# Kernel tuning notes

Measured on AMD Instinct MI355X. Metric: run time of the kernel, lower is better.

The kernel has to match this reference:

```python
"""Hybrid bidirectional encoder trunk: DEPTH post-norm (DeepNorm) layers run on two request groups with shared weights.

Per layer: half-step SwiGLU FFN -> parallel token mixers [windowed GQA with sink | dilated mixture attention | memory cross-attention]
merged by per-channel sigmoid gates + one output projection -> half-step SwiGLU FFN. Each sublayer: x <- LN(alpha*x + f(x)).
Inputs: x_prompt (BATCH, SEQ, D_MODEL), x_sample (DEC_BATCH, DEC_SEQ, D_MODEL), mem_prompt (BATCH, 256, D_MODEL),
mem_sample (DEC_BATCH, 256, D_MODEL), per-layer weights stacked on a leading DEPTH axis.
Outputs: (y_prompt (BATCH, SEQ, D_MODEL), y_sample (DEC_BATCH, DEC_SEQ, D_MODEL)).
"""
import jax, jax.numpy as jnp
from jax import lax
import numpy as np

D_MODEL = 1024
BATCH = 16
SEQ = 2048
DEPTH = 2
DEC_BATCH = 4
DEC_SEQ = 8192

HEAD_DIM = 64
A_HEADS = 8
A_KV_HEADS = 2
A_GROUP = A_HEADS // A_KV_HEADS
A_RADIUS = 128
B_HEADS = 8
B_CONFIGS = ((128, 1), (512, 4), (2048, 16))
M_HEADS = 4
M_HEAD_DIM = 128
N_MEM = 256
N_BRANCH = 3
BRANCH_WIDTH = 512
D_FF = 2816
LN_EPS = 1e-5
ALPHA = (2 * DEPTH) ** 0.25
BETA = (8 * DEPTH) ** -0.25
NEG_INF = -1e30

QA_COLS = A_HEADS * HEAD_DIM
KVA_COLS = 2 * A_KV_HEADS * HEAD_DIM
QKVB_COLS = 3 * B_HEADS * HEAD_DIM
QM_COLS = M_HEADS * M_HEAD_DIM
GATE_COLS = N_BRANCH * D_MODEL
IN_COLS = QA_COLS + KVA_COLS + QKVB_COLS + QM_COLS + GATE_COLS


def _alibi_slopes(n):
    return jnp.asarray(2.0 ** (-8.0 * np.arange(1, n + 1) / n), dtype=jnp.float32)


def _layer_norm(x, g, b):
    xf = x.astype(jnp.float32)
    mu = xf.mean(-1, keepdims=True)
    var = jnp.square(xf - mu).mean(-1, keepdims=True)
    return ((xf - mu) * lax.rsqrt(var + LN_EPS) * g.astype(jnp.float32) + b.astype(jnp.float32)).astype(x.dtype)


def _swiglu(x, w_in, w_out):
    gate, up = jnp.split(x @ w_in, 2, axis=-1)
    return (jax.nn.silu(gate) * up) @ w_out


def _banded_attention(q, k, v, radius, slopes, dist_scale, sink=None):
    """q: (B, L, Hkv, G, dh); k, v: (B, L, Hkv, dh). Query t attends keys s with |t-s| <= radius.
    ALiBi bias -slope * dist_scale * |t-s|; optional per-head sink logit (Hkv, G) in the denominator.
    Returns out (B, L, Hkv, G, dh) float32 and lse = log sum_s exp(score) (B, L, Hkv, G)."""
    bsz, length, n_kv, grp, dh = q.shape
    blk = radius
    nb = -(-length // blk)
    pad = nb * blk - length
    qb = jnp.pad(q, ((0, 0), (0, pad), (0, 0), (0, 0), (0, 0))).reshape(bsz, nb, blk, n_kv, grp, dh)

    def _blocks(t):
        tp = jnp.pad(t, ((0, 0), (blk, pad + blk), (0, 0), (0, 0))).reshape(bsz, nb + 2, blk, n_kv, dh)
        return jnp.concatenate([tp[:, :-2], tp[:, 1:-1], tp[:, 2:]], axis=2)

    kb, vb = _blocks(k), _blocks(v)
    s = jnp.einsum('bnqhgd,bnkhd->bnhgqk', qb, kb, preferred_element_type=jnp.float32) * (dh ** -0.5)
    qi = jnp.arange(blk)[:, None]
    ki = jnp.arange(3 * blk)[None, :]
    rel = ki - blk - qi
    dist = jnp.abs(rel).astype(jnp.float32) * dist_scale
    key_pos = jnp.arange(nb)[:, None, None] * blk - blk + ki[None]
    valid = (jnp.abs(rel)[None] <= radius) & (key_pos >= 0) & (key_pos < length)
    s = s - slopes[:, :, None, None] * dist
    s = jnp.where(valid[None, :, None, None], s, NEG_INF)
    m = s.max(-1)
    if sink is not None:
        m = jnp.maximum(m, sink[:, :, None])
    p = jnp.exp(s - m[..., None])
    denom = p.sum(-1)
    total = denom + jnp.exp(sink[:, :, None] - m) if sink is not None else denom
    o = jnp.einsum('bnhgqk,bnkhd->bnqhgd', p, vb.astype(jnp.float32))
    o = o / total.transpose(0, 1, 4, 2, 3)[..., None]
    o = o.reshape(bsz, nb * blk, n_kv, grp, dh)[:, :length]
    lse = (m + jnp.log(denom)).transpose(0, 1, 4, 2, 3).reshape(bsz, nb * blk, n_kv, grp)[:, :length]
    return o, lse


def _dilated_attention(q, k, v, slopes):
    """LongNet-style mixture of dilations, centred. q, k, v: (B, S, H, dh) -> (B, S, H, dh) float32."""
    bsz, seq, nh, dh = q.shape
    outs, lses = [], []
    for window, dil in B_CONFIGS:
        radius = window // (2 * dil)
        sub_len = seq // dil

        def _sub(t):
            return t.reshape(bsz, sub_len, dil, nh, dh).transpose(0, 2, 1, 3, 4).reshape(bsz * dil, sub_len, nh, dh)

        o, lse = _banded_attention(_sub(q)[:, :, :, None], _sub(k), _sub(v), radius, slopes[:, None], dil)
        outs.append(o.reshape(bsz, dil, sub_len, nh, dh).transpose(0, 2, 1, 3, 4).reshape(bsz, seq, nh, dh))
        lses.append(lse.reshape(bsz, dil, sub_len, nh).transpose(0, 2, 1, 3).reshape(bsz, seq, nh))
    w = jax.nn.softmax(jnp.stack(lses), axis=0)
    return jnp.einsum('cbsh,cbshd->bshd', w, jnp.stack(outs))


def _memory_attention(q, mem, w_mem_kv):
    """q: (B, S, M_HEADS, M_HEAD_DIM); mem: (B, N_MEM, D) -> (B, S, M_HEADS, M_HEAD_DIM) float32."""
    bsz, n_mem, _ = mem.shape
    km, vm = jnp.split(mem @ w_mem_kv, 2, axis=-1)
    km = km.reshape(bsz, n_mem, M_HEADS, M_HEAD_DIM)
    vm = vm.reshape(bsz, n_mem, M_HEADS, M_HEAD_DIM)
    s = jnp.einsum('bshd,bmhd->bhsm', q, km, preferred_element_type=jnp.float32) * (M_HEAD_DIM ** -0.5)
    p = jax.nn.softmax(s, axis=-1)
    return jnp.einsum('bhsm,bmhd->bshd', p, vm.astype(jnp.float32))


def _token_mix(x, mem, w_in, w_mem_kv, sink_a, w_branch, w_out):
    bsz, seq, _ = x.shape
    h = x @ w_in
    q_a, kv_a, qkv_b, q_m, gates = jnp.split(
        h, [QA_COLS, QA_COLS + KVA_COLS, QA_COLS + KVA_COLS + QKVB_COLS, QA_COLS + KVA_COLS + QKVB_COLS + QM_COLS], axis=-1)
    k_a, v_a = jnp.split(kv_a.reshape(bsz, seq, 2, A_KV_HEADS, HEAD_DIM), 2, axis=2)
    o_a, _ = _banded_attention(q_a.reshape(bsz, seq, A_KV_HEADS, A_GROUP, HEAD_DIM), k_a[:, :, 0], v_a[:, :, 0], A_RADIUS,
                               _alibi_slopes(A_HEADS).reshape(A_KV_HEADS, A_GROUP), 1,
                               sink=sink_a.astype(jnp.float32).reshape(A_KV_HEADS, A_GROUP))
    qkv_b = qkv_b.reshape(bsz, seq, 3, B_HEADS, HEAD_DIM)
    o_b = _dilated_attention(qkv_b[:, :, 0], qkv_b[:, :, 1], qkv_b[:, :, 2], _alibi_slopes(B_HEADS))
    o_m = _memory_attention(q_m.reshape(bsz, seq, M_HEADS, M_HEAD_DIM), mem, w_mem_kv)
    branches = jnp.stack([o_a.reshape(bsz, seq, BRANCH_WIDTH), o_b.reshape(bsz, seq, BRANCH_WIDTH),
                          o_m.reshape(bsz, seq, BRANCH_WIDTH)], axis=2).astype(x.dtype)
    proj = jnp.einsum('bsie,ied->bsid', branches, w_branch)
    g = jax.nn.sigmoid(gates).reshape(bsz, seq, N_BRANCH, D_MODEL)
    return (g * proj).sum(axis=2) @ w_out


def setup_inputs(seed: int = 0) -> dict:
    key = jax.random.key(seed)
    ks = jax.random.split(key, 20)
    f32 = jnp.float32

    def nrm(k, shape, scale):
        return jax.random.normal(k, shape, f32) * scale

    return {
        "x_prompt": nrm(ks[0], (BATCH, SEQ, D_MODEL), 1.0),
        "x_sample": nrm(ks[1], (DEC_BATCH, DEC_SEQ, D_MODEL), 1.0),
        "mem_prompt": nrm(ks[2], (BATCH, N_MEM, D_MODEL), 1.0),
        "mem_sample": nrm(ks[3], (DEC_BATCH, N_MEM, D_MODEL), 1.0),
        "ffn1_w_in": nrm(ks[4], (DEPTH, D_MODEL, 2 * D_FF), D_MODEL ** -0.5),
        "ffn1_w_out": nrm(ks[5], (DEPTH, D_FF, D_MODEL), BETA * D_FF ** -0.5),
        "ln1_g": 1.0 + nrm(ks[6], (DEPTH, D_MODEL), 0.02),
        "ln1_b": nrm(ks[7], (DEPTH, D_MODEL), 0.02),
        "w_in": nrm(ks[8], (DEPTH, D_MODEL, IN_COLS), D_MODEL ** -0.5),
        "w_mem_kv": nrm(ks[9], (DEPTH, D_MODEL, 2 * QM_COLS), D_MODEL ** -0.5),
        "sink_a": nrm(ks[10], (DEPTH, A_HEADS), 1.0),
        "w_branch": nrm(ks[11], (DEPTH, N_BRANCH, BRANCH_WIDTH, D_MODEL), BRANCH_WIDTH ** -0.5),
        "w_out": nrm(ks[12], (DEPTH, D_MODEL, D_MODEL), BETA * D_MODEL ** -0.5),
        "ln2_g": 1.0 + nrm(ks[13], (DEPTH, D_MODEL), 0.02),
        "ln2_b": nrm(ks[14], (DEPTH, D_MODEL), 0.02),
        "ffn2_w_in": nrm(ks[15], (DEPTH, D_MODEL, 2 * D_FF), D_MODEL ** -0.5),
        "ffn2_w_out": nrm(ks[16], (DEPTH, D_FF, D_MODEL), BETA * D_FF ** -0.5),
        "ln3_g": 1.0 + nrm(ks[17], (DEPTH, D_MODEL), 0.02),
        "ln3_b": nrm(ks[18], (DEPTH, D_MODEL), 0.02),
    }


def reference(x_prompt, x_sample, mem_prompt, mem_sample, ffn1_w_in, ffn1_w_out, ln1_g, ln1_b, w_in, w_mem_kv,
              sink_a, w_branch, w_out, ln2_g, ln2_b, ffn2_w_in, ffn2_w_out, ln3_g, ln3_b):
    def trunk(x, mem):
        for l in range(DEPTH):
            x = _layer_norm(ALPHA * x + 0.5 * _swiglu(x, ffn1_w_in[l], ffn1_w_out[l]), ln1_g[l], ln1_b[l])
            x = _layer_norm(ALPHA * x + _token_mix(x, mem, w_in[l], w_mem_kv[l], sink_a[l], w_branch[l], w_out[l]),
                            ln2_g[l], ln2_b[l])
            x = _layer_norm(ALPHA * x + 0.5 * _swiglu(x, ffn2_w_in[l], ffn2_w_out[l]), ln3_g[l], ln3_b[l])
        return x

    y_prompt = trunk(x_prompt, mem_prompt)
    y_sample = trunk(x_sample, mem_sample)
    return (y_prompt, y_sample)
```

## Files before the change

### kernel.hip

```cpp
#include <hip/hip_runtime.h>
#include <hip/hip_cooperative_groups.h>
#include <cstdio>
#include <cstdint>
namespace cg = cooperative_groups;

#define LAS __attribute__((address_space(3)))
typedef unsigned short bf16_t;
typedef short bf16x8 __attribute__((ext_vector_type(8)));
typedef short s16x4 __attribute__((ext_vector_type(4)));
typedef float f32x4 __attribute__((ext_vector_type(4)));
typedef float f32x2 __attribute__((ext_vector_type(2)));
typedef unsigned u32x4 __attribute__((ext_vector_type(4)));
typedef unsigned u32x2 __attribute__((ext_vector_type(2)));

constexpr int D = 1024, DFF = 2816, NLAYER = 2;
constexpr int TC = 16384;
constexpr int NCHUNK = 4;
constexpr int INC = 5888, PROJC = 2816, GATEC = 3072, BRC = 1536;
constexpr int NMEM = 256, MEMROWS = 5120;
constexpr float LN_EPS = 1e-5f;
constexpr float ALPHA = 1.41421356237309515f;
constexpr float LOG2E = 1.44269504088896341f;

constexpr size_t MiB = 1u << 20;
// ... 9 lines not shown
constexpr size_t U_H = 0;
constexpr size_t U_PROJ = 0;
constexpr size_t U_GATES = 88 * MiB;
constexpr size_t U_BR = 184 * MiB;
constexpr size_t U_BPART = 232 * MiB;
constexpr size_t U_LSE = 280 * MiB;
constexpr size_t U_MIXF = 0;
constexpr size_t U_MIXB = 232 * MiB;
constexpr size_t WS_X16 = WS_U + 282 * MiB;
constexpr size_t WS_CTL = WS_X16 + 32 * MiB;
constexpr size_t CTL_BYTES = 32768;
constexpr size_t CTL_XBUF = 65536;
constexpr size_t WS_END = WS_CTL + 1 * MiB;
static_assert(W_LAYER_ELEMS * 2 * 2 <= 100 * MiB, "weights fit");

constexpr int REP_ATT = 1, REP_UP = 1, REP_INPROJ = 1, REP_BR = 1, REP_PRO = 1, REP_SYNC = 1, REP_CMB = 1;
constexpr int LDS_BYTES = 147456 + 256;
constexpr int LDS_MISC = 147456;

__device__ __forceinline__ unsigned cvt_pk_bf16(float lo, float hi) { unsigned r; asm("v_cvt_pk_bf16_f32 %0, %1, %2" : "=v"(r) : "v"(lo), "v"(hi)); return r; }
__device__ __forceinline__ float bf_lo(unsigned u) { return __uint_as_float(u << 16); }
__device__ __forceinline__ float bf_hi(unsigned u) { return __uint_as_float(u & 0xffff0000u); }
typedef _Float16 f16x2 __attribute__((ext_vector_type(2)));
__device__ __forceinline__ unsigned cvt_pk_h(float lo, float hi) { const f16x2 v = {(_Float16)lo, (_Float16)hi}; return __builtin_bit_cast(unsigned, v); }
__device__ __forceinline__ float h_lo(unsigned u) { return (float)__builtin_bit_cast(f16x2, u)[0]; }
__device__ __forceinline__ float h_hi(unsigned u) { return (float)__builtin_bit_cast(f16x2, u)[1]; }
__device__ __forceinline__ float fast_exp2(float x) { return __builtin_amdgcn_exp2f(x); }
__device__ __forceinline__ float fast_rcp(float x) { return __builtin_amdgcn_rcpf(x); }
__device__ __forceinline__ float sigmoidf_fast(float v) { return fast_rcp(1.0f + fast_exp2(-LOG2E * v)); }
__device__ __forceinline__ float rowgrp_max(float m) {
    const auto r = __builtin_amdgcn_permlane16_swap(__float_as_uint(m), __float_as_uint(m), false, false);
    const float a = fmaxf(__uint_as_float(r[0]), __uint_as_float(r[1]));
    const auto r2 = __builtin_amdgcn_permlane32_swap(__float_as_uint(a), __float_as_uint(a), false, false);
    return fmaxf(__uint_as_float(r2[0]), __uint_as_float(r2[1]));
}
__device__ __forceinline__ float rowgrp_sum(float m) {
    const auto r = __builtin_amdgcn_permlane16_swap(__float_as_uint(m), __float_as_uint(m), false, false);
    const float a = __uint_as_float(r[0]) + __uint_as_float(r[1]);
    const auto r2 = __builtin_amdgcn_permlane32_swap(__float_as_uint(a), __float_as_uint(a), false, false);
    return __uint_as_float(r2[0]) + __uint_as_float(r2[1]);
}
__device__ __forceinline__ float wave_sum(float v) {
#pragma unroll
    for (int o = 1; o < 64; o <<= 1) v += __shfl_xor(v, o);
    return v;
}
// ... 88 lines not shown
    }
};

template <class Epi>
__device__ __forceinline__ void gemm_phase(LAS unsigned char* lds, const Gemm g, const Order& S, const Epi& E) {
    int tid = threadIdx.x; asm volatile("" : "+v"(tid));
    const int wid = __builtin_amdgcn_readfirstlane(tid >> 6), lane = tid & 63, wr = wid >> 2, wc = wid & 3, fr = lane & 15, fq = lane >> 4;
    const int K = g.K, nt = K / BK;
    unsigned voffA[2], voffB[2];
#pragma unroll
    for (int i = 0; i < 2; ++i) { int R, C; stage_rc(tid * 16 + i * 8192, R, C); const int Rb = Epi::PERM ? ((R & ~31) + perm32(R & 31)) : R;
        voffA[i] = (unsigned)(R * g.lda + C) * 2u; voffB[i] = (unsigned)(Rb * g.ldb + C) * 2u; }
    const size_t kstep = (size_t)(BK * 2);
    const size_t hstepA = (size_t)HALF * g.lda * 2, hstepB = (size_t)HALF * g.ldb * 2;
    const unsigned ldsw = (unsigned)wid * 1024u;
    const int aoff = lds_byte(wr * 64 + fr, fq * 8), boff = lds_byte(wc * 32 + fr, fq * 8);
#define PG8_SA(b, h) (((b) * 2 + (h)) * HTB)
#define PG8_SB(b, h) ((4 + (b) * 2 + (h)) * HTB)
#define PG8_STAGE(bufoff, gbase, voff) do { _Pragma("unroll") for (int _i = 0; _i < 2; ++_i) \
        __builtin_amdgcn_global_load_lds((const unsigned*)((const char*)(gbase) + (voff)[_i]), (LAS unsigned*)(lds + (bufoff) + ldsw + _i * 8192), 16, 0, 0); } while (0)
#define PG8_LDA(dst, b, h) do { _Pragma("unroll") for (int m = 0; m < 4; ++m) _Pragma("unroll") for (int k = 0; k < 2; ++k) dst[m][k] = *(const LAS bf16x8*)(lds + PG8_SA(b, h) + aoff + m * 2048 + k * 1024); } while (0)
#define PG8_LDB(dst, b, h) do { _Pragma("unroll") for (int n = 0; n < 2; ++n) _Pragma("unroll") for (int k = 0; k < 2; ++k) dst[n][k] = *(const LAS bf16x8*)(lds + PG8_SB(b, h) + boff + n * 2048 + k * 1024); } while (0)
#define PG8_MMA(ai, bj, At, Bt) do { __builtin_amdgcn_s_setprio(1); _Pragma("unroll") for (int m = 0; m < 4; ++m) _Pragma("unroll") for (int n = 0; n < 2; ++n) _Pragma("unroll") for (int k = 0; k < 2; ++k) \
        acc[ai][bj][m][n] = __builtin_amdgcn_mfma_f32_16x16x32_bf16(Bt[n][k], At[m][k], acc[ai][bj][m][n], 0, 0, 0); __builtin_amdgcn_s_setprio(0); } while (0)
#define PG8_WAIT_V(n) asm volatile("s_waitcnt vmcnt(" #n ")" ::: "memory")
#define PG8_WAIT_L(n) asm volatile("s_waitcnt lgkmcnt(" #n ")" ::: "memory")
#define PG8_BAR __builtin_amdgcn_s_barrier()
#define PG8_SCHED __builtin_amdgcn_sched_barrier(0)
    Unit cur, nxt; int ui = 0;
    if (!S.next(0, cur)) return;
    f32x4 acc[2][2][4][2];
#pragma unroll
    for (int a = 0; a < 2; ++a)
#pragma unroll
        for (int b = 0; b < 2; ++b)
#pragma unroll
            for (int m = 0; m < 4; ++m)
#pragma unroll
                for (int n = 0; n < 2; ++n) acc[a][b][m][n] = (f32x4){0.f, 0.f, 0.f, 0.f};
    bf16x8 At[4][2], B0[2][2], B1[2][2];
    const char* cA = (const char*)(g.A + (size_t)cur.pm * BM * g.lda + (size_t)cur.z * g.za);
    const char* cB = (const char*)(g.Bt + (size_t)cur.pn * BM * g.ldb + (size_t)cur.z * g.zb);
    constexpr bool ALIGN_EPI = Epi::ALIGN && !Epi::AFTER_DRAIN;
    PG8_STAGE(PG8_SB(0, 0), cB, voffB); PG8_STAGE(PG8_SB(0, 1), cB + hstepB, voffB); PG8_STAGE(PG8_SA(0, 0), cA, voffA); PG8_STAGE(PG8_SA(0, 1), cA + hstepA, voffA);
    if (wr == 1) PG8_BAR;
    PG8_WAIT_V(2); PG8_BAR;
    PG8_STAGE(PG8_SB(1, 0), cB + kstep, voffB); PG8_STAGE(PG8_SA(1, 0), cA + kstep, voffA); PG8_STAGE(PG8_SB(1, 1), cB + hstepB + kstep, voffB);
// ... 29 lines not shown
#pragma unroll
                    for (int n = 0; n < 2; ++n) acc[a][b][m][n] = (f32x4){0.f, 0.f, 0.f, 0.f};
        }
        cur = nxt; cA = nA; cB = nB; ++ui;
        if constexpr (ALIGN_EPI) { if (wr == 1) PG8_BAR; }
    }
    PG8_WAIT_V(0);
    if constexpr (!ALIGN_EPI) { if (wr == 0) PG8_BAR; }
    PG8_BAR;
    if constexpr (Epi::AFTER_DRAIN) E.fused(acc, cur, wr, wc, fr, fq, lds, wid, lane);
#undef PG8_SA
#undef PG8_SB
#undef PG8_STAGE
#undef PG8_LDA
#undef PG8_LDB
#undef PG8_MMA
#undef PG8_WAIT_V
#undef PG8_WAIT_L
#undef PG8_BAR
#undef PG8_SCHED
}

struct EpiSwiglu {
    static constexpr bool PERM = true, AFTER_DRAIN = false, KEEP_ACC = false, ALIGN = true;
    bf16_t* O; int ldc;
    __device__ __forceinline__ void operator()(const f32x4 (&acc)[2][2][4][2], const Unit& u, int wr, int wc, int fr, int fq) const {
        const int row0 = u.pm * BM + wr * 64 + fr, col0 = u.pn * HALF + wc * 32 + 8 * fq;
#pragma unroll
        for (int ai = 0; ai < 2; ++ai)
#pragma unroll
            for (int m = 0; m < 4; ++m) {
                bf16_t* rowp = O + (size_t)(row0 + ai * HALF + m * 16) * ldc + col0;
                float r[8];
#pragma unroll
                for (int n = 0; n < 2; ++n)
#pragma unroll
                    for (int j = 0; j < 4; ++j) { const float gv = acc[ai][0][m][n][j], uv = acc[ai][1][m][n][j]; r[n * 4 + j] = gv * uv * fast_rcp(1.0f + fast_exp2(-gv)); }
                u32x4 w; w.x = cvt_pk_bf16(r[0], r[1]); w.y = cvt_pk_bf16(r[2], r[3]); w.z = cvt_pk_bf16(r[4], r[5]); w.w = cvt_pk_bf16(r[6], r[7]);
                *(u32x4*)rowp = w;
            }
    }
};
struct EpiResidLN {
    static constexpr bool PERM = true, AFTER_DRAIN = true, KEEP_ACC = false, ALIGN = false;
    float* xout; bf16_t* X16; bf16_t* XB; const float* gam; const float* bet; float beta;
    unsigned long long* xbuf; unsigned* cnt; unsigned want;
    __device__ __forceinline__ void fused(f32x4 (&acc)[2][2][4][2], const Unit& u, int wr, int wc, int fr, int fq, LAS unsigned char* lds, int wid, int lane) const {
        LAS f32x2* P = (LAS f32x2*)lds;
        LAS f32x2* S = (LAS f32x2*)(lds + 8192);
        const int row0 = u.pm * BM + wr * 64 + fr, col0 = u.pn * BM + wc * 32 + 8 * fq;
        {
            u32x4 hw[2][2];
#pragma unroll
            for (int bj = 0; bj < 2; ++bj) hw[0][bj] = *(const u32x4*)(X16 + (size_t)row0 * D + col0 + bj * HALF);
#pragma unroll
            for (int gi = 0; gi < 8; ++gi) {
                const int ai = gi >> 2, m = gi & 3;
                if (gi + 1 < 8) { const int ai1 = (gi + 1) >> 2, m1 = (gi + 1) & 3;
#pragma unroll
                    for (int bj = 0; bj < 2; ++bj) hw[(gi + 1) & 1][bj] = *(const u32x4*)(X16 + (size_t)(row0 + ai1 * HALF + m1 * 16) * D + col0 + bj * HALF); }
                asm volatile("" ::: "memory");
#pragma unroll
                for (int bj = 0; bj < 2; ++bj) { const u32x4 h = hw[gi & 1][bj];
                    const f32x4 x0 = (f32x4){h_lo(h.x), h_hi(h.x), h_lo(h.y), h_hi(h.y)}, x1 = (f32x4){h_lo(h.z), h_hi(h.z), h_lo(h.w), h_hi(h.w)};
                    acc[ai][bj][m][0] = x0 * ALPHA + acc[ai][bj][m][0] * beta; acc[ai][bj][m][1] = x1 * ALPHA + acc[ai][bj][m][1] * beta; }
                asm volatile("" : "+v"(acc[ai][0][m][0]), "+v"(acc[ai][0][m][1]), "+v"(acc[ai][1][m][0]), "+v"(acc[ai][1][m][1]));
            }
        }
// ... 36 lines not shown
        if (lane < 32) {
            const unsigned long long* slot = xbuf + (size_t)((u.pm & 63) * BM + row) * 4; float mt[4], m2[4]; float ms = 0.f;
#pragma unroll
            for (int t = 0; t < 4; ++t) { const unsigned long long w = __hip_atomic_load(slot + t, __ATOMIC_RELAXED, __HIP_MEMORY_SCOPE_AGENT); mt[t] = __uint_as_float((unsigned)w); m2[t] = __uint_as_float((unsigned)(w >> 32)); ms += mt[t]; }
            const float mean = ms * 0.25f; float q = 0.f;
#pragma unroll
            for (int t = 0; t < 4; ++t) { const float dm = mt[t] - mean; q += m2[t] + 256.0f * dm * dm; }
            S[row] = (f32x2){mean, 1.0f / sqrtf(q * (1.0f / 1024.0f) + LN_EPS)};
        }
        asm volatile("s_waitcnt lgkmcnt(0)" ::: "memory"); __builtin_amdgcn_s_barrier(); asm volatile("" ::: "memory");
        f32x4 gv[2][2], bv[2][2];
#pragma unroll
        for (int bj = 0; bj < 2; ++bj)
#pragma unroll
            for (int n = 0; n < 2; ++n) { gv[bj][n] = *(const f32x4*)(gam + col0 + bj * HALF + 4 * n); bv[bj][n] = *(const f32x4*)(bet + col0 + bj * HALF + 4 * n); }
#pragma unroll
        for (int ai = 0; ai < 2; ++ai)
#pragma unroll
            for (int m = 0; m < 4; ++m) { const int r = ai * HALF + wr * 64 + m * 16 + fr; const f32x2 sr = S[r]; const size_t off = (size_t)(u.pm * BM + r) * D + col0;
#pragma unroll
                for (int bj = 0; bj < 2; ++bj) {
                    const f32x4 y0 = (acc[ai][bj][m][0] - sr.x) * sr.y * gv[bj][0] + bv[bj][0], y1 = (acc[ai][bj][m][1] - sr.x) * sr.y * gv[bj][1] + bv[bj][1];
                    if (xout) { *(f32x4*)(xout + off + bj * HALF) = y0; *(f32x4*)(xout + off + bj * HALF + 4) = y1; }
                    else { u32x4 hw; hw.x = cvt_pk_h(y0[0], y0[1]); hw.y = cvt_pk_h(y0[2], y0[3]); hw.z = cvt_pk_h(y1[0], y1[1]); hw.w = cvt_pk_h(y1[2], y1[3]); *(u32x4*)(X16 + off + bj * HALF) = hw;
                        u32x4 w; w.x = cvt_pk_bf16(y0[0], y0[1]); w.y = cvt_pk_bf16(y0[2], y0[3]); w.z = cvt_pk_bf16(y1[0], y1[1]); w.w = cvt_pk_bf16(y1[2], y1[3]); *(u32x4*)(XB + off + bj * HALF) = w; } }
                asm volatile("" ::: "memory"); }
    }
};
struct EpiInproj {
    static constexpr bool PERM = true, AFTER_DRAIN = false, KEEP_ACC = false, ALIGN = true;
    bf16_t* P; bf16_t* G;
    __device__ __forceinline__ void operator()(const f32x4 (&acc)[2][2][4][2], const Unit& u, int wr, int wc, int fr, int fq) const {
        const bool isg = u.pn >= 11;
        bf16_t* base = isg ? G : P; const int ldc = isg ? GATEC : PROJC; const int colt = isg ? (u.pn - 11) * BM : u.pn * BM;
        const int row0 = u.pm * BM + wr * 64 + fr, col0 = colt + wc * 32 + 8 * fq;
#pragma unroll
        for (int ai = 0; ai < 2; ++ai)
#pragma unroll
            for (int m = 0; m < 4; ++m) { bf16_t* rowp = base + (size_t)(row0 + ai * HALF + m * 16) * ldc + col0;
#pragma unroll
                for (int bj = 0; bj < 2; ++bj) { f32x4 v0 = acc[ai][bj][m][0], v1 = acc[ai][bj][m][1];
                    if (isg) {
#pragma unroll
                        for (int j = 0; j < 4; ++j) { v0[j] = fmaxf(sigmoidf_fast(v0[j]), 1e-30f); v1[j] = fmaxf(sigmoidf_fast(v1[j]), 1e-30f); } }
                    u32x4 w; w.x = cvt_pk_bf16(v0[0], v0[1]); w.y = cvt_pk_bf16(v0[2], v0[3]); w.z = cvt_pk_bf16(v1[0], v1[1]); w.w = cvt_pk_bf16(v1[2], v1[3]);
                    *(u32x4*)(rowp + bj * HALF) = w; } }
    }
};
struct EpiBf16Plain {
    static constexpr bool PERM = true, AFTER_DRAIN = false, KEEP_ACC = false, ALIGN = true;
    bf16_t* O; int ldc;
    __device__ __forceinline__ void operator()(const f32x4 (&acc)[2][2][4][2], const Unit& u, int wr, int wc, int fr, int fq) const {
        const int row0 = u.pm * BM + wr * 64 + fr, col0 = u.pn * BM + wc * 32 + 8 * fq;
#pragma unroll
        for (int ai = 0; ai < 2; ++ai)
#pragma unroll
            for (int m = 0; m < 4; ++m) { bf16_t* rowp = O + (size_t)(row0 + ai * HALF + m * 16) * ldc + col0;
#pragma unroll
                for (int bj = 0; bj < 2; ++bj) { const f32x4 v0 = acc[ai][bj][m][0], v1 = acc[ai][bj][m][1];
                    u32x4 w; w.x = cvt_pk_bf16(v0[0], v0[1]); w.y = cvt_pk_bf16(v0[2], v0[3]); w.z = cvt_pk_bf16(v1[0], v1[1]); w.w = cvt_pk_bf16(v1[2], v1[3]);
                    *(u32x4*)(rowp + bj * HALF) = w; } }
    }
};
struct EpiBranch {
    static constexpr bool PERM = true, AFTER_DRAIN = false, KEEP_ACC = true, ALIGN = true;
    const bf16_t* G; bf16_t* O;
    __device__ __forceinline__ void operator()(f32x4 (&acc)[2][2][4][2], const Unit& u, int wr, int wc, int fr, int fq) const {
        const int row0 = u.pm * BM + wr * 64 + fr, col0 = u.pn * BM + wc * 32 + 8 * fq;
        const bool mid = u.z < 2;
        const bf16_t* g0p = G + (size_t)u.z * D + col0; const bf16_t* g1p = G + (size_t)(mid ? u.z + 1 : u.z) * D + col0;
        u32x4 gq[2][2][2];
#pragma unroll
        for (int bj = 0; bj < 2; ++bj) { gq[0][bj][0] = *(const u32x4*)(g0p + (size_t)row0 * GATEC + bj * HALF); gq[0][bj][1] = *(const u32x4*)(g1p + (size_t)row0 * GATEC + bj * HALF); }
#pragma unroll
        for (int gi = 0; gi < 8; ++gi) {
            const int ai = gi >> 2, m = gi & 3; const size_t row = (size_t)(row0 + ai * HALF + m * 16);
            if (gi + 1 < 8) { const size_t row1 = (size_t)(row0 + ((gi + 1) >> 2) * HALF + ((gi + 1) & 3) * 16);
#pragma unroll
                for (int bj = 0; bj < 2; ++bj) { gq[(gi + 1) & 1][bj][0] = *(const u32x4*)(g0p + row1 * GATEC + bj * HALF); gq[(gi + 1) & 1][bj][1] = *(const u32x4*)(g1p + row1 * GATEC + bj * HALF); } }
            asm volatile("" ::: "memory");
#pragma unroll
            for (int bj = 0; bj < 2; ++bj) {
                const int col = col0 + bj * HALF;
                const u32x4 gw = gq[gi & 1][bj][0];
                f32x4 g0 = (f32x4){bf_lo(gw.x), bf_hi(gw.x), bf_lo(gw.y), bf_hi(gw.y)}, g1 = (f32x4){bf_lo(gw.z), bf_hi(gw.z), bf_lo(gw.w), bf_hi(gw.w)};
                if (mid) {
                    const u32x4 nw = gq[gi & 1][bj][1];
#pragma unroll
                    for (int j = 0; j < 2; ++j) { const unsigned a = j == 0 ? nw.x : nw.y, b = j == 0 ? nw.z : nw.w;
                        g0[2 * j] *= fast_rcp(bf_lo(a)); g0[2 * j + 1] *= fast_rcp(bf_hi(a)); g1[2 * j] *= fast_rcp(bf_lo(b)); g1[2 * j + 1] *= fast_rcp(bf_hi(b)); }
                    acc[ai][bj][m][0] *= g0; acc[ai][bj][m][1] *= g1;
                } else {
                    const f32x4 v0 = g0 * acc[ai][bj][m][0], v1 = g1 * acc[ai][bj][m][1];
                    u32x4 w; w.x = cvt_pk_bf16(v0[0], v0[1]); w.y = cvt_pk_bf16(v0[2], v0[3]); w.z = cvt_pk_bf16(v1[0], v1[1]); w.w = cvt_pk_bf16(v1[2], v1[3]);
                    *(u32x4*)(O + row * D + col) = w; }
            }
            asm volatile("" : "+v"(acc[ai][0][m][0]), "+v"(acc[ai][0][m][1]), "+v"(acc[ai][1][m][0]), "+v"(acc[ai][1][m][1]));
        }
    }
};
}

__device__ __forceinline__ void tr_item(const float* W, int ldw, bf16_t* WT, int ldt, int k0, int n0, int c0, float scale, LAS float* scr, int lane) {
    float wv[32];
#pragma unroll
    for (int i = 0; i < 32; ++i) wv[i] = W[(size_t)(k0 + 2 * i + (lane >> 5)) * ldw + c0 + (lane & 31)];
#pragma unroll
    for (int i = 0; i < 32; ++i) scr[(2 * i + (lane >> 5)) * 33 + (lane & 31)] = wv[i];
    asm volatile("s_waitcnt lgkmcnt(0)" ::: "memory");
    const int c = lane & 7;
#pragma unroll
    for (int j = 0; j < 4; ++j) { const int n = (lane >> 3) + 8 * j; const LAS float* sp = scr + (8 * c) * 33 + n;
        u32x4 o; o.x = cvt_pk_bf16(sp[0 * 33] * scale, sp[1 * 33] * scale); o.y = cvt_pk_bf16(sp[2 * 33] * scale, sp[3 * 33] * scale);
        o.z = cvt_pk_bf16(sp[4 * 33] * scale, sp[5 * 33] * scale); o.w = cvt_pk_bf16(sp[6 * 33] * scale, sp[7 * 33] * scale);
        *(u32x4*)(WT + (size_t)(n0 + n) * ldt + k0 + 8 * c) = o; }
    asm volatile("s_waitcnt lgkmcnt(0)" ::: "memory");
}
template <int MODE>
__device__ __forceinline__ void tr_matrix(const float* W, int K, int N, int ldw, bf16_t* WT, int ldt, LAS float* scr, int gw, int ngw, int lane) {
    const int nblk = N / 32, nitems = (K / 64) * nblk;
    for (int it = gw; it < nitems; it += ngw) {
        const int kb = it / nblk, nb = it - kb * nblk, n0 = nb * 32; int c0 = n0; float scale = 1.f;
        if (MODE == 1) { const int tile = n0 >> 8, bj = (n0 >> 7) & 1, c = n0 & 127; c0 = bj * DFF + tile * 128 + c; scale = bj ? 0.6931471805599453f : LOG2E; }
        if (MODE == 2) { if (n0 < 512 || (n0 >= 768 && n0 < 1280)) scale = 0.125f * LOG2E; else if (n0 >= 2304 && n0 < 2816) scale = 0.08838834764831845f * LOG2E; }
        tr_item(W, ldw, WT, ldt, kb * 64, n0, c0, scale, scr, lane);
    }
}

struct AttnP {
    const bf16_t *q, *k, *v; bf16_t* o; float* lse;
    int q_rs, q_toff, kv_rs, o_rs, o_toff, lse_rs, lse_toff;
    int qpos0, qpos_tstep, k_lo, nsteps, sub_len, radius;
    float slope2, slope_tmul;
    float sink2[4];
};
__device__ __forceinline__ s16x4 vtr(const LAS unsigned char* p) {
    typedef short v4i16_t __attribute__((ext_vector_type(4)));
    return __builtin_bit_cast(s16x4, __builtin_amdgcn_ds_read_tr16_b64_v4i16((LAS v4i16_t*)p));
}
template <int DH, int NT, int MODE>
__device__ __forceinline__ void attn_item(const AttnP& P, LAS unsigned char* vl, int lane_in, const LAS unsigned char* kl = nullptr) {
    int lane = lane_in; asm volatile("" : "+v"(lane));
    constexpr bool MASK = MODE < 2, SINK = MODE == 0, LSE = MODE == 1, INLDS = MODE == 3;
    constexpr int NSTEPS = MODE == 0 ? 9 : (MODE == 1 ? 6 : 8), QTSTEP = MODE == 1 ? 16 : 0;
    constexpr float RADF = MODE == 0 ? 128.f : 64.f, SLOPE_TMUL = MODE == 0 ? 0.5f : 1.0f;
    constexpr int KS = DH / 32, ND = DH / 16, VP = DH * 2 + 32, NVL = DH / 16;
    const int fr = lane & 15, g = lane >> 4;
    bf16x8 qf[NT][KS];
// ... 120 lines not shown
    const float* in[19];
    float* out; unsigned char* ws;
};

__global__ void __launch_bounds__(512, 2) mega_fwd(Args args) {
    extern __shared__ __attribute__((aligned(16))) unsigned char lds_raw[];
    LAS unsigned char* lds = (LAS unsigned char*)lds_raw;
    cg::grid_group grid = cg::this_grid();
    const int G = gridDim.x, bx = blockIdx.x;
    volatile LAS unsigned* MISC = (volatile LAS unsigned*)(lds + LDS_MISC);
    if (threadIdx.x < 32) MISC[threadIdx.x] = 0u;
    __syncthreads();
    grid.sync();
    const XcdBarrier bar = xcd_barrier_post((unsigned*)(args.ws + WS_CTL), MISC + 8);
    constexpr int PH_PER_CHUNK = NLAYER * 9, NPH = 2 + NCHUNK * PH_PER_CHUNK;
    for (int ph_i = 0; ph_i < NPH; ++ph_i) {
        int ph = ph_i; asm volatile("" : "+s"(ph));
        int lane = threadIdx.x & 63; asm volatile("" : "+v"(lane));
        const int wave = __builtin_amdgcn_readfirstlane(threadIdx.x >> 6);
        const int vcu = (G % 8 == 0) ? (bx % 8) * (G / 8) + bx / 8 : bx;
        const int gw = vcu * 8 + wave, NGW = G * 8;
        unsigned char* ws = args.ws;
        bf16_t* Wb = (bf16_t*)(ws + WS_W); bf16_t* Wmem = (bf16_t*)(ws + WS_WMEM); bf16_t* memb = (bf16_t*)(ws + WS_MEMB); bf16_t* memkv = (bf16_t*)(ws + WS_MEMKV);
        bf16_t* xb = (bf16_t*)(ws + WS_XB);
        bf16_t* hb = (bf16_t*)(ws + WS_U + U_H); bf16_t* proj = (bf16_t*)(ws + WS_U + U_PROJ); bf16_t* gates = (bf16_t*)(ws + WS_U + U_GATES); bf16_t* br = (bf16_t*)(ws + WS_U + U_BR);
        bf16_t* bpart = (bf16_t*)(ws + WS_U + U_BPART); float* lseb = (float*)(ws + WS_U + U_LSE); float* mixf = (float*)(ws + WS_U + U_MIXF); bf16_t* mixb = (bf16_t*)(ws + WS_U + U_MIXB);
        int load_chunk = -1;
        if (ph == 0) { for (int rep = 0; rep < REP_PRO; ++rep) {
            LAS float* scr = (LAS float*)(lds + wave * 16384);
            for (int l = 0; l < NLAYER; ++l) {
                bf16_t* WL = Wb + (size_t)l * W_LAYER_ELEMS;
                tr_matrix<1>(args.in[4] + (size_t)l * D * 2 * DFF, D, 2 * DFF, 2 * DFF, WL + OFF_W1IN, D, scr, gw, NGW, lane);
                tr_matrix<0>(args.in[5] + (size_t)l * DFF * D, DFF, D, D, WL + OFF_W1OUT, DFF, scr, gw, NGW, lane);
                tr_matrix<2>(args.in[8] + (size_t)l * D * INC, D, INC, INC, WL + OFF_WIN, D, scr, gw, NGW, lane);
                tr_matrix<0>(args.in[9] + (size_t)l * D * 1024, D, 1024, 1024, Wmem + (size_t)l * 1024 * D, D, scr, gw, NGW, lane);
                for (int i = 0; i < 3; ++i) tr_matrix<0>(args.in[11] + ((size_t)l * 3 + i) * 512 * D, 512, D, D, WL + OFF_WBR + (size_t)i * D * 512, 512, scr, gw, NGW, lane);
                tr_matrix<0>(args.in[12] + (size_t)l * D * D, D, D, D, WL + OFF_WOUT, D, scr, gw, NGW, lane);
                tr_matrix<1>(args.in[15] + (size_t)l * D * 2 * DFF, D, 2 * DFF, 2 * DFF, WL + OFF_W2IN, D, scr, gw, NGW, lane);
                tr_matrix<0>(args.in[16] + (size_t)l * DFF * D, DFF, D, D, WL + OFF_W2OUT, DFF, scr, gw, NGW, lane);
            }
            for (int m = gw; m < MEMROWS; m += NGW) {
                const float* src = (m < 4096) ? args.in[2] + (size_t)m * D : args.in[3] + (size_t)(m - 4096) * D;
#pragma unroll
                for (int j = 0; j < 4; ++j) { const f32x4 v = *((const f32x4*)src + lane + 64 * j); u32x2 w; w.x = cvt_pk_bf16(v[0], v[1]); w.y = cvt_pk_bf16(v[2], v[3]); *((u32x2*)(memb + (size_t)m * D) + lane + 64 * j) = w; }
            } }
            load_chunk = 0;
        } else if (ph == 1) {
            pg8::Gemm g{memb, Wmem, MEMROWS, 2048, D, D, D, 0, 0}; pg8::Order S; S.init(MEMROWS, 2048, 1, G, bx);
            pg8::EpiBf16Plain E{memkv, 2048};
            pg8::gemm_phase(lds, g, S, E);
        } else {
            const int q = ph - 2, c = q / PH_PER_CHUNK, r = q - c * PH_PER_CHUNK;
            const bool is_prompt = c < 2;
            float* X = args.out + (size_t)c * TC * D;
            const int L = is_prompt ? 2048 : 8192;
            {
                const int l = r / 9, k = r - l * 9;
                const bf16_t* WL = Wb + (size_t)l * W_LAYER_ELEMS;
                if (k == 0 || k == 7) {
                    pg8::Gemm g{xb, WL + (k == 0 ? OFF_W1IN : OFF_W2IN), TC, 2 * DFF, D, D, D, 0, 0}; pg8::Order S; S.init(TC, 2 * DFF, 1, G, bx); pg8::EpiSwiglu E{hb, DFF}; for (int rep = 0; rep < REP_UP; ++rep) pg8::gemm_phase(lds, g, S, E);
                    if (l == 0 && k == 0) {
                        const float* xin = is_prompt ? args.in[0] + (size_t)c * TC * D : args.in[1] + (size_t)(c - 2) * TC * D;
                        for (int m0 = gw; m0 < TC; m0 += 4 * NGW) {
                            f32x4 v[4][4];
#pragma unroll
                            for (int r = 0; r < 4; ++r) { const int mm = m0 + r * NGW; const size_t m = (size_t)(mm < TC ? mm : m0);
#pragma unroll
                                for (int j = 0; j < 4; ++j) v[r][j] = *((const f32x4*)(xin + m * D) + lane + 64 * j); }
#pragma unroll
                            for (int r = 0; r < 4; ++r) { const int mm = m0 + r * NGW; if (mm >= TC) continue;
#pragma unroll
                                for (int j = 0; j < 4; ++j) { u32x2 hw; hw.x = cvt_pk_h(v[r][j][0], v[r][j][1]); hw.y = cvt_pk_h(v[r][j][2], v[r][j][3]); *((u32x2*)((bf16_t*)(ws + WS_X16) + (size_t)mm * D) + lane + 64 * j) = hw; } }
                        }
                    }
                } else if (k == 1 || k == 8 || k == 6) {
                    const bool ffn = (k != 6); const int sidx = (k == 1) ? 0 : (k == 6 ? 1 : 2);
                    const bool last = (l == NLAYER - 1 && k == 8);
                    pg8::Gemm g{ffn ? hb : mixb, WL + (k == 1 ? OFF_W1OUT : (k == 8 ? OFF_W2OUT : OFF_WOUT)), TC, D, ffn ? DFF : D, ffn ? DFF : D, ffn ? DFF : D, 0, 0};
                    pg8::Order S; S.init(TC, D, 1, G, bx);
                    const int nuse = (c * NLAYER + l) * 3 + sidx;
                    pg8::EpiResidLN E{last ? X : nullptr, (bf16_t*)(ws + WS_X16), xb, args.in[sidx == 0 ? 6 : (sidx == 1 ? 13 : 17)] + l * D, args.in[sidx == 0 ? 7 : (sidx == 1 ? 14 : 18)] + l * D, ffn ? 0.5f : 1.0f,
                                      (unsigned long long*)(ws + WS_CTL + CTL_XBUF), (unsigned*)(ws + WS_CTL + 16384), 32u * (unsigned)(nuse + 1)};
                    pg8::gemm_phase(lds, g, S, E);
                    if (last && c + 1 < NCHUNK) load_chunk = c + 1;
                } else if (k == 2) {
                    pg8::Gemm g{xb, WL + OFF_WIN, TC, INC, D, D, D, 0, 0}; pg8::Order S; S.init(TC, INC, 1, G, bx); pg8::EpiInproj E{proj, gates}; for (int rep = 0; rep < REP_INPROJ; ++rep) pg8::gemm_phase(lds, g, S, E);
                } else if (k == 3) {
                    LAS unsigned char* vl = lds + wave * 9216;
                    const float* sink = args.in[10] + l * 8;
                    const int memrow0 = is_prompt ? c * 8 * NMEM : 4096 + (c - 2) * 2 * NMEM;
                    for (int rep = 0; rep < REP_ATT; ++rep) {
                    for (int u = vcu; u < 256; u += G) {
                        const int nqb = L / 256; const int qb = u % nqb, hh = (u / nqb) & 3, sq = u / (nqb * 4);
                        const bf16_t* mb = memkv + (size_t)(memrow0 + sq * NMEM) * 2048 + l * 1024 + hh * 128;
                        __syncthreads();
#pragma unroll 2
                        for (int j = 0; j < 8; ++j) { const int idx = j * 512 + (int)threadIdx.x, rrow = idx >> 4, pc = idx & 15;
                            const u32x4 kv = *(const u32x4*)(mb + (size_t)rrow * 2048 + pc * 8), vv = *(const u32x4*)(mb + 512 + (size_t)rrow * 2048 + pc * 8);
                            *(LAS u32x4*)(lds + rrow * 288 + pc * 16) = kv; *(LAS u32x4*)(lds + 73728 + rrow * 288 + pc * 16) = vv; }
                        __syncthreads();
                        AttnP P;
                        const int tok0 = sq * L + qb * 256 + wave * 32;
                        P.q = proj + (size_t)tok0 * PROJC + 2304 + hh * 128; P.q_rs = PROJC; P.q_toff = 16 * PROJC;
                        P.k = mb; P.v = mb + 512; P.kv_rs = 2048;
// ... 43 lines not shown
                        const int h = lane >> 3;
                        float l0[4], l1[4], l2[4]; u32x4 a[4], b[4], cc[4];
#pragma unroll
                        for (int r = 0; r < 4; ++r) { const int mm = m0 + r * NGW; const size_t m = (size_t)(mm < TC ? mm : m0);
                            l0[r] = lseb[m * 8 + h]; l1[r] = lseb[(size_t)TC * 8 + m * 8 + h]; l2[r] = lseb[(size_t)2 * TC * 8 + m * 8 + h];
                            a[r] = *((const u32x4*)(bpart + m * 512) + lane); b[r] = *((const u32x4*)(bpart + (size_t)TC * 512 + m * 512) + lane); cc[r] = *((const u32x4*)(bpart + (size_t)2 * TC * 512 + m * 512) + lane); }
#pragma unroll
                        for (int r = 0; r < 4; ++r) { const int mm = m0 + r * NGW; if (mm >= TC) continue;
                            const float mx = fmaxf(l0[r], fmaxf(l1[r], l2[r])); float w0 = fast_exp2(l0[r] - mx), w1 = fast_exp2(l1[r] - mx), w2 = fast_exp2(l2[r] - mx); const float inv = 1.0f / (w0 + w1 + w2); w0 *= inv; w1 *= inv; w2 *= inv;
                            u32x4 w;
                            w.x = cvt_pk_bf16(w0 * bf_lo(a[r].x) + w1 * bf_lo(b[r].x) + w2 * bf_lo(cc[r].x), w0 * bf_hi(a[r].x) + w1 * bf_hi(b[r].x) + w2 * bf_hi(cc[r].x));
                            w.y = cvt_pk_bf16(w0 * bf_lo(a[r].y) + w1 * bf_lo(b[r].y) + w2 * bf_lo(cc[r].y), w0 * bf_hi(a[r].y) + w1 * bf_hi(b[r].y) + w2 * bf_hi(cc[r].y));
                            w.z = cvt_pk_bf16(w0 * bf_lo(a[r].z) + w1 * bf_lo(b[r].z) + w2 * bf_lo(cc[r].z), w0 * bf_hi(a[r].z) + w1 * bf_hi(b[r].z) + w2 * bf_hi(cc[r].z));
                            w.w = cvt_pk_bf16(w0 * bf_lo(a[r].w) + w1 * bf_lo(b[r].w) + w2 * bf_lo(cc[r].w), w0 * bf_hi(a[r].w) + w1 * bf_hi(b[r].w) + w2 * bf_hi(cc[r].w));
                            *((u32x4*)(br + (size_t)mm * BRC + 512) + lane) = w; }
                    }
                } else {
                    pg8::Gemm g{br, WL + OFF_WBR, TC, D, 512, BRC, 512, 512, (size_t)D * 512}; pg8::Order S; S.init(TC, D, 3, G, bx); pg8::EpiBranch E{gates, mixb}; for (int rep = 0; rep < REP_BR; ++rep) pg8::gemm_phase(lds, g, S, E);
                }
            }
        }
        if (load_chunk >= 0) {
            const float* xin = load_chunk < 2 ? args.in[0] + (size_t)load_chunk * TC * D : args.in[1] + (size_t)(load_chunk - 2) * TC * D;
            for (int m0 = gw; m0 < TC; m0 += 4 * NGW) {
                f32x4 v[4][4];
#pragma unroll
                for (int r = 0; r < 4; ++r) { const int mm = m0 + r * NGW; const size_t m = (size_t)(mm < TC ? mm : m0);
#pragma unroll
                    for (int j = 0; j < 4; ++j) v[r][j] = *((const f32x4*)(xin + m * D) + lane + 64 * j); }
#pragma unroll
                for (int r = 0; r < 4; ++r) { const int mm = m0 + r * NGW; if (mm >= TC) continue;
#pragma unroll
                    for (int j = 0; j < 4; ++j) { u32x2 w; w.x = cvt_pk_bf16(v[r][j][0], v[r][j][1]); w.y = cvt_pk_bf16(v[r][j][2], v[r][j][3]); *((u32x2*)(xb + (size_t)mm * D) + lane + 64 * j) = w; } }
            }
        }
        for (int rep = 0; rep < REP_SYNC; ++rep) xcd_barrier(bar);
    }
}

extern "C" void kernel_launch(void* const* d_in, const int* in_sizes, int n_in, void* d_out, int out_size, void* d_ws, size_t ws_size, hipStream_t stream) {
    static int grid = 0;
    if (grid == 0) {
        if (n_in != 19 || ws_size < WS_END) { fprintf(stderr, "kernel_launch: need 19 inputs and %zu bytes of workspace; got %d, %zu\n", (size_t)WS_END, n_in, ws_size); grid = -1; return; }
        int dev = 0, cus = 0, per_cu = 0;
        hipGetDevice(&dev); hipDeviceGetAttribute(&cus, hipDeviceAttributeMultiprocessorCount, dev);
        if (hipFuncSetAttribute((const void*)mega_fwd, hipFuncAttributeMaxDynamicSharedMemorySize, LDS_BYTES) != hipSuccess) { fprintf(stderr, "kernel_launch: hipFuncSetAttribute failed\n"); grid = -1; return; }
        if (hipOccupancyMaxActiveBlocksPerMultiprocessor(&per_cu, (const void*)mega_fwd, 512, LDS_BYTES) != hipSuccess || per_cu < 1) { fprintf(stderr, "kernel_launch: occupancy query says %d\n", per_cu); per_cu = 1; }
        (void)hipGetLastError();
        grid = cus;
        if (grid != 256) { fprintf(stderr, "kernel_launch: built for a 256-CU device (fused LayerNorm epilogue needs one 256x256 unit per workgroup); got %d CUs\n", cus); grid = -1; return; }
    }
    if (grid < 0) return;
    if (hipMemsetAsync((char*)d_ws + WS_CTL, 0, CTL_BYTES, stream) != hipSuccess) { fprintf(stderr, "kernel_launch: memset failed\n"); return; }
    Args a{};
    for (int i = 0; i < 19; ++i) a.in[i] = (const float*)d_in[i];
    a.out = (float*)d_out; a.ws = (unsigned char*)d_ws;
// ... 5 lines not shown
```

Measured before the change: 8.216 ms.

## Feed FFN-up and in-proj GEMMs with fp16 activations; drop duplicate bf16 copy

The SwiGLU up-projection and input-projection GEMMs now use fp16 MFMA. Their weights are transposed to fp16 and their activations come from the fp16 X16 buffer. Because of this, the residual-LayerNorm epilogue no longer writes a second bf16 copy of the normalized activations. It only writes fp16, which removes one store stream per LN epilogue. The initial per-chunk load also writes fp16 into ping-ponged buffers, keyed on chunk parity, in place of the separate load at layer 0. The risk is fp16 range overflow on activations or weights, and a correctness risk if other consumers still read the now-stale bf16 xb buffer.

New measurement: 8.186 ms. No clear change (-0.4%).

```diff
diff --git a/kernel.hip b/kernel.hip
--- a/kernel.hip
+++ b/kernel.hip
@@ -55,6 +55,7 @@
 __device__ __forceinline__ float bf_lo(unsigned u) { return __uint_as_float(u << 16); }
 __device__ __forceinline__ float bf_hi(unsigned u) { return __uint_as_float(u & 0xffff0000u); }
 typedef _Float16 f16x2 __attribute__((ext_vector_type(2)));
+typedef _Float16 f16x8 __attribute__((ext_vector_type(8)));
 __device__ __forceinline__ unsigned cvt_pk_h(float lo, float hi) { const f16x2 v = {(_Float16)lo, (_Float16)hi}; return __builtin_bit_cast(unsigned, v); }
 __device__ __forceinline__ float h_lo(unsigned u) { return (float)__builtin_bit_cast(f16x2, u)[0]; }
 __device__ __forceinline__ float h_hi(unsigned u) { return (float)__builtin_bit_cast(f16x2, u)[1]; }
@@ -189,7 +190,8 @@
 #define PG8_LDA(dst, b, h) do { _Pragma("unroll") for (int m = 0; m < 4; ++m) _Pragma("unroll") for (int k = 0; k < 2; ++k) dst[m][k] = *(const LAS bf16x8*)(lds + PG8_SA(b, h) + aoff + m * 2048 + k * 1024); } while (0)
 #define PG8_LDB(dst, b, h) do { _Pragma("unroll") for (int n = 0; n < 2; ++n) _Pragma("unroll") for (int k = 0; k < 2; ++k) dst[n][k] = *(const LAS bf16x8*)(lds + PG8_SB(b, h) + boff + n * 2048 + k * 1024); } while (0)
 #define PG8_MMA(ai, bj, At, Bt) do { __builtin_amdgcn_s_setprio(1); _Pragma("unroll") for (int m = 0; m < 4; ++m) _Pragma("unroll") for (int n = 0; n < 2; ++n) _Pragma("unroll") for (int k = 0; k < 2; ++k) \
-        acc[ai][bj][m][n] = __builtin_amdgcn_mfma_f32_16x16x32_bf16(Bt[n][k], At[m][k], acc[ai][bj][m][n], 0, 0, 0); __builtin_amdgcn_s_setprio(0); } while (0)
+        acc[ai][bj][m][n] = Epi::F16A ? __builtin_amdgcn_mfma_f32_16x16x32_f16(__builtin_bit_cast(f16x8, Bt[n][k]), __builtin_bit_cast(f16x8, At[m][k]), acc[ai][bj][m][n], 0, 0, 0) \
+                                      : __builtin_amdgcn_mfma_f32_16x16x32_bf16(Bt[n][k], At[m][k], acc[ai][bj][m][n], 0, 0, 0); __builtin_amdgcn_s_setprio(0); } while (0)
 #define PG8_WAIT_V(n) asm volatile("s_waitcnt vmcnt(" #n ")" ::: "memory")
 #define PG8_WAIT_L(n) asm volatile("s_waitcnt lgkmcnt(" #n ")" ::: "memory")
 #define PG8_BAR __builtin_amdgcn_s_barrier()
@@ -265,7 +267,7 @@
 }
 
 struct EpiSwiglu {
-    static constexpr bool PERM = true, AFTER_DRAIN = false, KEEP_ACC = false, ALIGN = true;
+    static constexpr bool PERM = true, AFTER_DRAIN = false, KEEP_ACC = false, ALIGN = true, F16A = true;
     bf16_t* O; int ldc;
     __device__ __forceinline__ void operator()(const f32x4 (&acc)[2][2][4][2], const Unit& u, int wr, int wc, int fr, int fq) const {
         const int row0 = u.pm * BM + wr * 64 + fr, col0 = u.pn * HALF + wc * 32 + 8 * fq;
@@ -285,8 +287,8 @@
     }
 };
 struct EpiResidLN {
-    static constexpr bool PERM = true, AFTER_DRAIN = true, KEEP_ACC = false, ALIGN = false;
-    float* xout; bf16_t* X16; bf16_t* XB; const float* gam; const float* bet; float beta;
+    static constexpr bool PERM = true, AFTER_DRAIN = true, KEEP_ACC = false, ALIGN = false, F16A = false;
+    float* xout; bf16_t* X16; const float* gam; const float* bet; float beta;
     unsigned long long* xbuf; unsigned* cnt; unsigned want;
     __device__ __forceinline__ void fused(f32x4 (&acc)[2][2][4][2], const Unit& u, int wr, int wc, int fr, int fq, LAS unsigned char* lds, int wid, int lane) const {
         LAS f32x2* P = (LAS f32x2*)lds;
@@ -369,13 +371,12 @@
                 for (int bj = 0; bj < 2; ++bj) {
                     const f32x4 y0 = (acc[ai][bj][m][0] - sr.x) * sr.y * gv[bj][0] + bv[bj][0], y1 = (acc[ai][bj][m][1] - sr.x) * sr.y * gv[bj][1] + bv[bj][1];
                     if (xout) { *(f32x4*)(xout + off + bj * HALF) = y0; *(f32x4*)(xout + off + bj * HALF + 4) = y1; }
-                    else { u32x4 hw; hw.x = cvt_pk_h(y0[0], y0[1]); hw.y = cvt_pk_h(y0[2], y0[3]); hw.z = cvt_pk_h(y1[0], y1[1]); hw.w = cvt_pk_h(y1[2], y1[3]); *(u32x4*)(X16 + off + bj * HALF) = hw;
-                        u32x4 w; w.x = cvt_pk_bf16(y0[0], y0[1]); w.y = cvt_pk_bf16(y0[2], y0[3]); w.z = cvt_pk_bf16(y1[0], y1[1]); w.w = cvt_pk_bf16(y1[2], y1[3]); *(u32x4*)(XB + off + bj * HALF) = w; } }
+                    else { u32x4 hw; hw.x = cvt_pk_h(y0[0], y0[1]); hw.y = cvt_pk_h(y0[2], y0[3]); hw.z = cvt_pk_h(y1[0], y1[1]); hw.w = cvt_pk_h(y1[2], y1[3]); *(u32x4*)(X16 + off + bj * HALF) = hw; } }
                 asm volatile("" ::: "memory"); }
     }
 };
 struct EpiInproj {
-    static constexpr bool PERM = true, AFTER_DRAIN = false, KEEP_ACC = false, ALIGN = true;
+    static constexpr bool PERM = true, AFTER_DRAIN = false, KEEP_ACC = false, ALIGN = true, F16A = true;
     bf16_t* P; bf16_t* G;
     __device__ __forceinline__ void operator()(const f32x4 (&acc)[2][2][4][2], const Unit& u, int wr, int wc, int fr, int fq) const {
         const bool isg = u.pn >= 11;
@@ -395,7 +396,7 @@
     }
 };
 struct EpiBf16Plain {
-    static constexpr bool PERM = true, AFTER_DRAIN = false, KEEP_ACC = false, ALIGN = true;
+    static constexpr bool PERM = true, AFTER_DRAIN = false, KEEP_ACC = false, ALIGN = true, F16A = false;
     bf16_t* O; int ldc;
     __device__ __forceinline__ void operator()(const f32x4 (&acc)[2][2][4][2], const Unit& u, int wr, int wc, int fr, int fq) const {
         const int row0 = u.pm * BM + wr * 64 + fr, col0 = u.pn * BM + wc * 32 + 8 * fq;
@@ -410,7 +411,7 @@
     }
 };
 struct EpiBranch {
-    static constexpr bool PERM = true, AFTER_DRAIN = false, KEEP_ACC = true, ALIGN = true;
+    static constexpr bool PERM = true, AFTER_DRAIN = false, KEEP_ACC = true, ALIGN = true, F16A = false;
     const bf16_t* G; bf16_t* O;
     __device__ __forceinline__ void operator()(f32x4 (&acc)[2][2][4][2], const Unit& u, int wr, int wc, int fr, int fq) const {
         const int row0 = u.pm * BM + wr * 64 + fr, col0 = u.pn * BM + wc * 32 + 8 * fq;
@@ -448,6 +449,7 @@
 };
 }
 
+template <bool F16>
 __device__ __forceinline__ void tr_item(const float* W, int ldw, bf16_t* WT, int ldt, int k0, int n0, int c0, float scale, LAS float* scr, int lane) {
     float wv[32];
 #pragma unroll
@@ -458,8 +460,9 @@
     const int c = lane & 7;
 #pragma unroll
     for (int j = 0; j < 4; ++j) { const int n = (lane >> 3) + 8 * j; const LAS float* sp = scr + (8 * c) * 33 + n;
-        u32x4 o; o.x = cvt_pk_bf16(sp[0 * 33] * scale, sp[1 * 33] * scale); o.y = cvt_pk_bf16(sp[2 * 33] * scale, sp[3 * 33] * scale);
-        o.z = cvt_pk_bf16(sp[4 * 33] * scale, sp[5 * 33] * scale); o.w = cvt_pk_bf16(sp[6 * 33] * scale, sp[7 * 33] * scale);
+        u32x4 o;
+        if (F16) { o.x = cvt_pk_h(sp[0 * 33] * scale, sp[1 * 33] * scale); o.y = cvt_pk_h(sp[2 * 33] * scale, sp[3 * 33] * scale); o.z = cvt_pk_h(sp[4 * 33] * scale, sp[5 * 33] * scale); o.w = cvt_pk_h(sp[6 * 33] * scale, sp[7 * 33] * scale); }
+        else { o.x = cvt_pk_bf16(sp[0 * 33] * scale, sp[1 * 33] * scale); o.y = cvt_pk_bf16(sp[2 * 33] * scale, sp[3 * 33] * scale); o.z = cvt_pk_bf16(sp[4 * 33] * scale, sp[5 * 33] * scale); o.w = cvt_pk_bf16(sp[6 * 33] * scale, sp[7 * 33] * scale); }
         *(u32x4*)(WT + (size_t)(n0 + n) * ldt + k0 + 8 * c) = o; }
     asm volatile("s_waitcnt lgkmcnt(0)" ::: "memory");
 }
@@ -470,7 +473,7 @@
         const int kb = it / nblk, nb = it - kb * nblk, n0 = nb * 32; int c0 = n0; float scale = 1.f;
         if (MODE == 1) { const int tile = n0 >> 8, bj = (n0 >> 7) & 1, c = n0 & 127; c0 = bj * DFF + tile * 128 + c; scale = bj ? 0.6931471805599453f : LOG2E; }
         if (MODE == 2) { if (n0 < 512 || (n0 >= 768 && n0 < 1280)) scale = 0.125f * LOG2E; else if (n0 >= 2304 && n0 < 2816) scale = 0.08838834764831845f * LOG2E; }
-        tr_item(W, ldw, WT, ldt, kb * 64, n0, c0, scale, scr, lane);
+        tr_item<(MODE == 1 || MODE == 2)>(W, ldw, WT, ldt, kb * 64, n0, c0, scale, scr, lane);
     }
 }
 
@@ -637,7 +640,6 @@
         const int gw = vcu * 8 + wave, NGW = G * 8;
         unsigned char* ws = args.ws;
         bf16_t* Wb = (bf16_t*)(ws + WS_W); bf16_t* Wmem = (bf16_t*)(ws + WS_WMEM); bf16_t* memb = (bf16_t*)(ws + WS_MEMB); bf16_t* memkv = (bf16_t*)(ws + WS_MEMKV);
-        bf16_t* xb = (bf16_t*)(ws + WS_XB);
         bf16_t* hb = (bf16_t*)(ws + WS_U + U_H); bf16_t* proj = (bf16_t*)(ws + WS_U + U_PROJ); bf16_t* gates = (bf16_t*)(ws + WS_U + U_GATES); bf16_t* br = (bf16_t*)(ws + WS_U + U_BR);
         bf16_t* bpart = (bf16_t*)(ws + WS_U + U_BPART); float* lseb = (float*)(ws + WS_U + U_LSE); float* mixf = (float*)(ws + WS_U + U_MIXF); bf16_t* mixb = (bf16_t*)(ws + WS_U + U_MIXB);
         int load_chunk = -1;
@@ -669,32 +671,19 @@
             const bool is_prompt = c < 2;
             float* X = args.out + (size_t)c * TC * D;
             const int L = is_prompt ? 2048 : 8192;
+            bf16_t* xb = (bf16_t*)(ws + ((c & 1) ? WS_XB : WS_X16));
             {
                 const int l = r / 9, k = r - l * 9;
                 const bf16_t* WL = Wb + (size_t)l * W_LAYER_ELEMS;
                 if (k == 0 || k == 7) {
                     pg8::Gemm g{xb, WL + (k == 0 ? OFF_W1IN : OFF_W2IN), TC, 2 * DFF, D, D, D, 0, 0}; pg8::Order S; S.init(TC, 2 * DFF, 1, G, bx); pg8::EpiSwiglu E{hb, DFF}; for (int rep = 0; rep < REP_UP; ++rep) pg8::gemm_phase(lds, g, S, E);
-                    if (l == 0 && k == 0) {
-                        const float* xin = is_prompt ? args.in[0] + (size_t)c * TC * D : args.in[1] + (size_t)(c - 2) * TC * D;
-                        for (int m0 = gw; m0 < TC; m0 += 4 * NGW) {
-                            f32x4 v[4][4];
-#pragma unroll
-                            for (int r = 0; r < 4; ++r) { const int mm = m0 + r * NGW; const size_t m = (size_t)(mm < TC ? mm : m0);
-#pragma unroll
-                                for (int j = 0; j < 4; ++j) v[r][j] = *((const f32x4*)(xin + m * D) + lane + 64 * j); }
-#pragma unroll
-                            for (int r = 0; r < 4; ++r) { const int mm = m0 + r * NGW; if (mm >= TC) continue;
-#pragma unroll
-                                for (int j = 0; j < 4; ++j) { u32x2 hw; hw.x = cvt_pk_h(v[r][j][0], v[r][j][1]); hw.y = cvt_pk_h(v[r][j][2], v[r][j][3]); *((u32x2*)((bf16_t*)(ws + WS_X16) + (size_t)mm * D) + lane + 64 * j) = hw; } }
-                        }
-                    }
                 } else if (k == 1 || k == 8 || k == 6) {
                     const bool ffn = (k != 6); const int sidx = (k == 1) ? 0 : (k == 6 ? 1 : 2);
                     const bool last = (l == NLAYER - 1 && k == 8);
                     pg8::Gemm g{ffn ? hb : mixb, WL + (k == 1 ? OFF_W1OUT : (k == 8 ? OFF_W2OUT : OFF_WOUT)), TC, D, ffn ? DFF : D, ffn ? DFF : D, ffn ? DFF : D, 0, 0};
                     pg8::Order S; S.init(TC, D, 1, G, bx);
                     const int nuse = (c * NLAYER + l) * 3 + sidx;
-                    pg8::EpiResidLN E{last ? X : nullptr, (bf16_t*)(ws + WS_X16), xb, args.in[sidx == 0 ? 6 : (sidx == 1 ? 13 : 17)] + l * D, args.in[sidx == 0 ? 7 : (sidx == 1 ? 14 : 18)] + l * D, ffn ? 0.5f : 1.0f,
+                    pg8::EpiResidLN E{last ? X : nullptr, xb, args.in[sidx == 0 ? 6 : (sidx == 1 ? 13 : 17)] + l * D, args.in[sidx == 0 ? 7 : (sidx == 1 ? 14 : 18)] + l * D, ffn ? 0.5f : 1.0f,
                                       (unsigned long long*)(ws + WS_CTL + CTL_XBUF), (unsigned*)(ws + WS_CTL + 16384), 32u * (unsigned)(nuse + 1)};
                     pg8::gemm_phase(lds, g, S, E);
                     if (last && c + 1 < NCHUNK) load_chunk = c + 1;
@@ -784,6 +773,7 @@
         }
         if (load_chunk >= 0) {
             const float* xin = load_chunk < 2 ? args.in[0] + (size_t)load_chunk * TC * D : args.in[1] + (size_t)(load_chunk - 2) * TC * D;
+            bf16_t* xnext = (bf16_t*)(ws + ((load_chunk & 1) ? WS_XB : WS_X16));
             for (int m0 = gw; m0 < TC; m0 += 4 * NGW) {
                 f32x4 v[4][4];
 #pragma unroll
@@ -793,7 +783,7 @@
 #pragma unroll
                 for (int r = 0; r < 4; ++r) { const int mm = m0 + r * NGW; if (mm >= TC) continue;
 #pragma unroll
-                    for (int j = 0; j < 4; ++j) { u32x2 w; w.x = cvt_pk_bf16(v[r][j][0], v[r][j][1]); w.y = cvt_pk_bf16(v[r][j][2], v[r][j][3]); *((u32x2*)(xb + (size_t)mm * D) + lane + 64 * j) = w; } }
+                    for (int j = 0; j < 4; ++j) { u32x2 w; w.x = cvt_pk_h(v[r][j][0], v[r][j][1]); w.y = cvt_pk_h(v[r][j][2], v[r][j][3]); *((u32x2*)(xnext + (size_t)mm * D) + lane + 64 * j) = w; } }
             }
         }
         for (int rep = 0; rep < REP_SYNC; ++rep) xcd_barrier(bar);
```
